# Kernel optimization log

Hardware: AMD Instinct MI355X
Metric: run time of the kernel (lower is better)

The kernel has to match this reference:

```python
"""Hybrid decoder layer stack (DEPTH layers), causal.

Per layer, each sub-layer sandwiched by RMSNorm (pre-norm on its input, post-norm on its output before the residual add):
  1) parallel token-mixing sub-layer (Griffin-style gated merge):
       one combined input projection -> [q|k|v of 3 dilated-attention head groups | u|v of spatial-gating MLP]
       A: LongNet dilated sliding-window attention, groups (128,1),(512,4),(2048,16), partial rotary,
          group outputs combined with weights proportional to their softmax denominators
       B: chunked gMLP spatial gating, chunks of 128 positions, causal lower-triangular W_s per channel group
       each branch projected to D_MODEL, merged by per-channel sigmoid gates from the normalised input, one output projection
  2) cross-attention (4 heads) into 256 memory tokens
  3) squared-ReLU MLP (4 * D_MODEL)
Inputs: x (BATCH, SEQ, D_MODEL) f32, mem (BATCH, 256, D_MODEL) f32, positions (BATCH, SEQ) int32, per-layer weights.
Output: (BATCH, SEQ, D_MODEL).
"""
import jax, jax.numpy as jnp
from jax import lax

D_MODEL = 4096
BATCH = 4
SEQ = 4096
DEPTH = 1

HEAD_DIM = 128
ATTN_GROUPS = ((128, 1), (512, 4), (2048, 16))
N_ATTN_GROUPS = len(ATTN_GROUPS)
HEADS_PER_GROUP = D_MODEL // 512
ATTN_WIDTH = HEADS_PER_GROUP * HEAD_DIM
ATTN_QKV_WIDTH = N_ATTN_GROUPS * ATTN_WIDTH
BAND_BLOCK = 128
SGU_WIDTH = D_MODEL // 2
SGU_GROUP_CH = 128
SGU_GROUPS = SGU_WIDTH // SGU_GROUP_CH
CHUNK = 128
IN_WIDTH = 3 * ATTN_QKV_WIDTH + 2 * SGU_WIDTH
ROPE_THETA = 500000.0
ROT_DIM = HEAD_DIM // 4
XA_HEADS = 4
XA_WIDTH = XA_HEADS * HEAD_DIM
N_MEM = 256
D_FF = 4 * D_MODEL
EPS = 1e-6
NEG = -1e30


def rms_norm(x, g):
    x32 = x.astype(jnp.float32)
    y = x32 * lax.rsqrt(jnp.mean(x32 * x32, axis=-1, keepdims=True) + EPS)
    return (y * g.astype(jnp.float32)).astype(x.dtype)


def layer_norm(x, g, b):
    x32 = x.astype(jnp.float32)
    mu = jnp.mean(x32, axis=-1, keepdims=True)
    var = jnp.mean(jnp.square(x32 - mu), axis=-1, keepdims=True)
    y = (x32 - mu) * lax.rsqrt(var + EPS)
    return (y * g.astype(jnp.float32) + b.astype(jnp.float32)).astype(x.dtype)


def rope_tables(positions):
    inv = ROPE_THETA ** (-jnp.arange(0, ROT_DIM, 2, dtype=jnp.float32) / ROT_DIM)
    ang = positions.astype(jnp.float32)[..., None] * inv
    return jnp.cos(ang), jnp.sin(ang)


def apply_partial_rope(t, cos, sin):
    c = cos[:, :, None, None, :].astype(t.dtype)
    s = sin[:, :, None, None, :].astype(t.dtype)
    half = ROT_DIM // 2
    t1, t2, rest = t[..., :half], t[..., half:ROT_DIM], t[..., ROT_DIM:]
    return jnp.concatenate([t1 * c - t2 * s, t2 * c + t1 * s, rest], axis=-1)


def banded_causal_attention(q, k, v, n_back):
    """Causal sliding window over a sequence: query i sees keys i-n_back..i.
    q,k,v: (N, L, H, hd) (q pre-scaled). Returns out (N, L, H, hd), lse (N, L, H) f32."""
    N, L, H, hd = q.shape
    nb = -(-L // BAND_BLOCK)
    Lp = nb * BAND_BLOCK
    pad = Lp - L
    qb = jnp.pad(q, ((0, 0), (0, pad), (0, 0), (0, 0))).reshape(N, nb, BAND_BLOCK, H, hd)
    kp = jnp.pad(k, ((0, 0), (BAND_BLOCK, pad), (0, 0), (0, 0))).reshape(N, nb + 1, BAND_BLOCK, H, hd)
    vp = jnp.pad(v, ((0, 0), (BAND_BLOCK, pad), (0, 0), (0, 0))).reshape(N, nb + 1, BAND_BLOCK, H, hd)
    kw = jnp.concatenate([kp[:, :-1], kp[:, 1:]], axis=2)
    vw = jnp.concatenate([vp[:, :-1], vp[:, 1:]], axis=2)
    qi = jnp.arange(BAND_BLOCK)[:, None]
    kj = jnp.arange(2 * BAND_BLOCK)[None, :]
    dist = qi + BAND_BLOCK - kj
    keypos = jnp.arange(nb)[:, None, None] * BAND_BLOCK - BAND_BLOCK + kj[None]
    mask = (dist >= 0)[None] & (dist <= n_back)[None] & (keypos >= 0)
    s = jnp.einsum('nbqhd,nbkhd->nbhqk', qb, kw).astype(jnp.float32)
    s = jnp.where(mask[None, :, None], s, NEG)
    lse = jax.nn.logsumexp(s, axis=-1)
    p = jnp.exp(s - lse[..., None])
    o = jnp.einsum('nbhqk,nbkhd->nbqhd', p.astype(v.dtype), vw)
    o = o.reshape(N, Lp, H, hd)[:, :L]
    lse = lse.transpose(0, 1, 3, 2).reshape(N, Lp, H)[:, :L]
    return o, lse


def dilated_causal_attention(q, k, v, window, dilation):
    """Query t attends to t, t-d, t-2d, ... down to t-window (keys gathered by stride d).
    Positions of one residue class mod d form a subsequence; in it the pattern is a causal
    window of window//d steps. q,k,v: (B, S, H, hd). Returns (B,S,H,hd), lse (B,S,H)."""
    B, S, H, hd = q.shape
    L = S // dilation

    def to_res(t):
        return t.reshape(B, L, dilation, H, hd).transpose(0, 2, 1, 3, 4).reshape(B * dilation, L, H, hd)

    o, lse = banded_causal_attention(to_res(q), to_res(k), to_res(v), window // dilation)
    o = o.reshape(B, dilation, L, H, hd).transpose(0, 2, 1, 3, 4).reshape(B, S, H, hd)
    lse = lse.reshape(B, dilation, L, H).transpose(0, 2, 1, 3).reshape(B, S, H)
    return o, lse


def setup_inputs(seed: int = 0) -> dict:
    key = jax.random.key(seed)
    ks = jax.random.split(key, 32)
    f32 = jnp.float32

    def nrm(k, shape, fan_in):
        return jax.random.normal(k, shape, f32) * (fan_in ** -0.5)

    def gain(k, shape):
        return 1.0 + 0.05 * jax.random.normal(k, shape, f32)

    x = jax.random.normal(ks[0], (BATCH, SEQ, D_MODEL), f32)
    mem = jax.random.normal(ks[1], (BATCH, N_MEM, D_MODEL), f32)
    offset = jax.random.randint(ks[2], (BATCH, 1), 0, 1024, dtype=jnp.int32)
    positions = offset + jnp.arange(SEQ, dtype=jnp.int32)[None, :]
    return {
        "x": x,
        "mem": mem,
        "positions": positions,
        "mix_pre_g": gain(ks[3], (DEPTH, D_MODEL)),
        "w_in": nrm(ks[4], (DEPTH, D_MODEL, IN_WIDTH), D_MODEL),
        "sgu_ln_g": gain(ks[5], (DEPTH, SGU_WIDTH)),
        "sgu_ln_b": 0.01 * jax.random.normal(ks[6], (DEPTH, SGU_WIDTH), f32),
        "w_spatial": nrm(ks[7], (DEPTH, SGU_GROUPS, CHUNK, CHUNK), CHUNK),
        "b_spatial": 1.0 + 0.01 * jax.random.normal(ks[8], (DEPTH, SGU_GROUPS, CHUNK), f32),
        "w_branch_a": nrm(ks[9], (DEPTH, ATTN_WIDTH, D_MODEL), ATTN_WIDTH),
        "w_branch_b": nrm(ks[10], (DEPTH, SGU_WIDTH, D_MODEL), SGU_WIDTH),
        "w_gate": nrm(ks[11], (DEPTH, D_MODEL, 2 * D_MODEL), D_MODEL),
        "b_gate": 0.01 * jax.random.normal(ks[12], (DEPTH, 2 * D_MODEL), f32),
        "w_out": nrm(ks[13], (DEPTH, D_MODEL, D_MODEL), D_MODEL),
        "mix_post_g": gain(ks[14], (DEPTH, D_MODEL)),
        "xa_pre_g": gain(ks[15], (DEPTH, D_MODEL)),
        "mem_norm_g": gain(ks[16], (DEPTH, D_MODEL)),
        "w_xq": nrm(ks[17], (DEPTH, D_MODEL, XA_WIDTH), D_MODEL),
        "w_xk": nrm(ks[18], (DEPTH, D_MODEL, XA_WIDTH), D_MODEL),
        "w_xv": nrm(ks[19], (DEPTH, D_MODEL, XA_WIDTH), D_MODEL),
        "w_xo": nrm(ks[20], (DEPTH, XA_WIDTH, D_MODEL), XA_WIDTH),
        "xa_post_g": gain(ks[21], (DEPTH, D_MODEL)),
        "mlp_pre_g": gain(ks[22], (DEPTH, D_MODEL)),
        "w_up": nrm(ks[23], (DEPTH, D_MODEL, D_FF), D_MODEL),
        "w_down": nrm(ks[24], (DEPTH, D_FF, D_MODEL), D_FF),
        "mlp_post_g": gain(ks[25], (DEPTH, D_MODEL)),
    }


def reference(x, mem, positions, mix_pre_g, w_in, sgu_ln_g, sgu_ln_b, w_spatial, b_spatial,
              w_branch_a, w_branch_b, w_gate, b_gate, w_out, mix_post_g, xa_pre_g, mem_norm_g,
              w_xq, w_xk, w_xv, w_xo, xa_post_g, mlp_pre_g, w_up, w_down, mlp_post_g):
    B, S, _ = x.shape
    M = mem.shape[1]
    dt = x.dtype
    scale = HEAD_DIM ** -0.5
    cos, sin = rope_tables(positions)
    causal_tri = jnp.tril(jnp.ones((CHUNK, CHUNK), dtype=dt))

    for l in range(DEPTH):
        h = rms_norm(x, mix_pre_g[l])
        proj = h @ w_in[l]
        q_all, k_all, v_all, u_b, v_b = jnp.split(
            proj, [ATTN_QKV_WIDTH, 2 * ATTN_QKV_WIDTH, 3 * ATTN_QKV_WIDTH,
                   3 * ATTN_QKV_WIDTH + SGU_WIDTH], axis=-1)
        gshape = (B, S, N_ATTN_GROUPS, HEADS_PER_GROUP, HEAD_DIM)
        q_all = apply_partial_rope(q_all.reshape(gshape), cos, sin) * jnp.asarray(scale, dt)
        k_all = apply_partial_rope(k_all.reshape(gshape), cos, sin)
        v_all = v_all.reshape(gshape)

        outs, lses = [], []
        for g, (window, dilation) in enumerate(ATTN_GROUPS):
            o, lse = dilated_causal_attention(q_all[:, :, g], k_all[:, :, g], v_all[:, :, g],
                                              window, dilation)
            outs.append(o)
            lses.append(lse)
        alpha = jax.nn.softmax(jnp.stack(lses, axis=0), axis=0)
        y_a = jnp.sum(alpha[..., None] * jnp.stack(outs, axis=0).astype(jnp.float32), axis=0)
        y_a = y_a.astype(dt).reshape(B, S, ATTN_WIDTH)

        u_b = jax.nn.gelu(u_b)
        v_b = layer_norm(jax.nn.gelu(v_b), sgu_ln_g[l], sgu_ln_b[l])
        vc = v_b.reshape(B, S // CHUNK, CHUNK, SGU_GROUPS, SGU_GROUP_CH)
        ws = w_spatial[l] * causal_tri
        mixed = jnp.einsum('gij,bnjgc->bnigc', ws, vc) + b_spatial[l].T[None, None, :, :, None]
        y_b = u_b * mixed.reshape(B, S, SGU_WIDTH)

        gates = jax.nn.sigmoid(h @ w_gate[l] + b_gate[l])
        g_a, g_b = jnp.split(gates, 2, axis=-1)
        merged = g_a * (y_a @ w_branch_a[l]) + g_b * (y_b @ w_branch_b[l])
        x = x + rms_norm(merged @ w_out[l], mix_post_g[l])

        h = rms_norm(x, xa_pre_g[l])
        m = rms_norm(mem, mem_norm_g[l])
        q = (h @ w_xq[l]).reshape(B, S, XA_HEADS, HEAD_DIM) * jnp.asarray(scale, dt)
        k = (m @ w_xk[l]).reshape(B, M, XA_HEADS, HEAD_DIM)
        v = (m @ w_xv[l]).reshape(B, M, XA_HEADS, HEAD_DIM)
        p = jax.nn.softmax(jnp.einsum('bshd,bmhd->bhsm', q, k).astype(jnp.float32), axis=-1)
        o = jnp.einsum('bhsm,bmhd->bshd', p.astype(dt), v).reshape(B, S, XA_WIDTH)
        x = x + rms_norm(o @ w_xo[l], xa_post_g[l])

        h = rms_norm(x, mlp_pre_g[l])
        a = jnp.square(jax.nn.relu(h @ w_up[l]))
        x = x + rms_norm(a @ w_down[l], mlp_post_g[l])
    return x
```

## Files before the change

### kernel.hip

```cpp
#include <hip/hip_runtime.h>
#include <cstdio>
#include <cstdint>
namespace pg8 {
#define PG8_LAS __attribute__((address_space(3)))
typedef unsigned short bf16_t;
typedef short bf16x8 __attribute__((ext_vector_type(8)));
typedef float f32x4 __attribute__((ext_vector_type(4)));
typedef unsigned u32x4 __attribute__((ext_vector_type(4)));
constexpr int BM = 256, BK = 64, HALF = 128, HTB = HALF * BK * 2  , STAGE_BYTES = 8 * HTB, NXCD = 8, WGM = 8;

__host__ __device__ __forceinline__ int lds_byte(int r, int c) { const int st = (r >> 4) * 2 + (c >> 5), rr = r & 15, cc = c & 31, ob = rr * 64 + cc * 2; return st * 1024 + (ob ^ (((ob >> 9) & 1) << 5)); }
__host__ __device__ __forceinline__ void stage_rc(int b, int& R, int& C) { const int st = b / 1024, sb = b % 1024, swz = sb ^ (((sb >> 9) & 1) << 5); R = (st >> 1) * 16 + swz / 64; C = (st & 1) * 32 + (swz % 64) / 2; }
__host__ __device__ __forceinline__ int perm32(int rho) { const int n = rho >> 4, i = rho & 15; return 8 * (i >> 2) + 4 * n + (i & 3); }

struct Unit { int pm, pn; };
struct Gemm { const bf16_t* A; const bf16_t* Bt; int M, N, K; };

struct StaticOrder {
    int nM, nN, nwg, G, c;
    __host__ __device__ void init(int M, int N, int G_, int c_) { nM = M / BM; nN = N / BM; nwg = nM * nN; G = G_; c = c_; }
    __host__ __device__ bool next(int i, Unit& u) const {
        const long L = (long)i * G + c; if (L >= nwg) return false;
        int wgid = (int)L; { const int q = nwg / NXCD, r = nwg % NXCD, xcd = wgid % NXCD, off = wgid / NXCD; wgid = (xcd < r ? xcd * (q + 1) : r * (q + 1) + (xcd - r) * q) + off; }
        const int nig = WGM * nN, gid = wgid / nig, fm = gid * WGM, gsz = (nM - fm) < WGM ? (nM - fm) : WGM;
// ... 64 lines not shown
    static constexpr bool PERM = true, AFTER_DRAIN = false, HAS_MID = true;
    const bf16_t* G; bf16_t* MG; int tmid;
    __device__ __forceinline__ void mid(f32x4 (&acc)[2][2][4][2], const Unit& u, int wr, int wc, int fr, int fq) const {
        const int row0 = u.pm * BM + wr * 64 + fr, col0 = u.pn * BM + wc * 32 + 8 * fq;
        size_t off0 = (size_t)row0 * 8192 + col0; asm volatile("" : "+v"(off0));
#pragma unroll
        for (int ai = 0; ai < 2; ++ai)
#pragma unroll
            for (int m = 0; m < 4; ++m) { const bf16_t* gp = G + off0 + (size_t)(ai * HALF + m * 16) * 8192;
#pragma unroll
                for (int bj = 0; bj < 2; ++bj) { f32x4 a0, a1, b0, b1; unpack8(*(const u32x4*)(gp + bj * HALF), a0, a1); unpack8(*(const u32x4*)(gp + 4096 + bj * HALF), b0, b1);
#pragma unroll
                    for (int e = 0; e < 4; ++e) { a0[e] *= __builtin_amdgcn_rcpf(fmaxf(b0[e], 1e-20f)); a1[e] *= __builtin_amdgcn_rcpf(fmaxf(b1[e], 1e-20f)); }
                    acc[ai][bj][m][0] *= a0; acc[ai][bj][m][1] *= a1; }
                asm volatile("" ::: "memory"); }
    }
    __device__ __forceinline__ void operator()(const f32x4 (&acc)[2][2][4][2], const Unit& u, int wr, int wc, int fr, int fq) const {
        const int row0 = u.pm * BM + wr * 64 + fr, col0 = u.pn * BM + wc * 32 + 8 * fq;
#pragma unroll
        for (int ai = 0; ai < 2; ++ai)
#pragma unroll
            for (int m = 0; m < 4; ++m) { const size_t row = (size_t)(row0 + ai * HALF + m * 16);
#pragma unroll
                for (int bj = 0; bj < 2; ++bj) { f32x4 b0, b1; unpack8(*(const u32x4*)(G + row * 8192 + 4096 + col0 + bj * HALF), b0, b1);
                    b0 = __builtin_elementwise_max(b0, (f32x4){1e-20f, 1e-20f, 1e-20f, 1e-20f}); b1 = __builtin_elementwise_max(b1, (f32x4){1e-20f, 1e-20f, 1e-20f, 1e-20f});
                    *(u32x4*)(MG + row * 4096 + col0 + bj * HALF) = pack8(acc[ai][bj][m][0] * b0, acc[ai][bj][m][1] * b1); } }
    }
};
struct EpiProj {
    static constexpr bool PERM = true, AFTER_DRAIN = false, HAS_MID = false;
    bf16_t *Q, *K, *V, *U, *VB, *G; const float* rope; const float* bgate; float* lnstat;
    __device__ __forceinline__ void operator()(const f32x4 (&acc)[2][2][4][2], const Unit& u, int wr, int wc, int fr, int fq) const {
        const int pn = u.pn, row0 = u.pm * BM + wr * 64 + fr, lc0 = wc * 32 + 8 * fq;
        const int t12 = pn % 12, grp = t12 >> 2, sh = 2 * grp, hd0 = (t12 & 3) * 2;
        if (pn < 24) {
            bf16_t* base = pn < 12 ? Q : K; const float sgn = (fq & 2) ? 1.f : -1.f;
#pragma unroll
            for (int ai = 0; ai < 2; ++ai)
#pragma unroll
                for (int m = 0; m < 4; ++m) { const size_t row = (size_t)(row0 + ai * HALF + m * 16); const int tt = (int)row & 4095, slot = (tt & ((1 << sh) - 1)) * (4096 >> sh) + (tt >> sh);
                    bf16_t* rowp = base + ((((row >> 12) * 3 + grp) * 8 + hd0) * 4096 + slot) * 128 + lc0;
                    f32x4 c0 = {0.f, 0.f, 0.f, 0.f}, c1 = c0, s0 = c0, s1 = c0;
                    if (wc == 0) { const float* rp = rope + row * 32 + 8 * (fq & 1); c0 = *(const f32x4*)rp; c1 = *(const f32x4*)(rp + 4); s0 = *(const f32x4*)(rp + 16); s1 = *(const f32x4*)(rp + 20); }
#pragma unroll
                    for (int bj = 0; bj < 2; ++bj) { f32x4 v0 = acc[ai][bj][m][0], v1 = acc[ai][bj][m][1];
                        if (wc == 0) { f32x4 p0, p1;
#pragma unroll
                            for (int e = 0; e < 4; ++e) { p0[e] = __shfl_xor(v0[e], 32); p1[e] = __shfl_xor(v1[e], 32); }
                            v0 = v0 * c0 + (p0 * s0) * sgn; v1 = v1 * c1 + (p1 * s1) * sgn; }
                        *(u32x4*)(rowp + (size_t)bj * 4096 * 128) = pack8(v0, v1); } }
        } else if (pn < 36) {
#pragma unroll
            for (int ai = 0; ai < 2; ++ai)
#pragma unroll
                for (int m = 0; m < 4; ++m) { const size_t row = (size_t)(row0 + ai * HALF + m * 16); const int tt = (int)row & 4095, slot = (tt & ((1 << sh) - 1)) * (4096 >> sh) + (tt >> sh);
                    bf16_t* rowp = V + ((((row >> 12) * 3 + grp) * 8 + hd0) * 4096 + slot) * 128 + lc0;
#pragma unroll
                    for (int bj = 0; bj < 2; ++bj) *(u32x4*)(rowp + (size_t)bj * 4096 * 128) = pack8(acc[ai][bj][m][0], acc[ai][bj][m][1]); }
        } else if (pn < 44) {
            const int colt = (pn - 36) * BM + lc0;
#pragma unroll
            for (int ai = 0; ai < 2; ++ai)
#pragma unroll
                for (int m = 0; m < 4; ++m) { bf16_t* rowp = U + (size_t)(row0 + ai * HALF + m * 16) * 2048 + colt;
#pragma unroll
                    for (int bj = 0; bj < 2; ++bj) *(u32x4*)(rowp + bj * HALF) = pack8(gelu4(acc[ai][bj][m][0]), gelu4(acc[ai][bj][m][1])); }
        } else if (pn < 52) {
            const int colt = (pn - 44) * BM + lc0;
#pragma unroll
            for (int ai = 0; ai < 2; ++ai)
#pragma unroll
                for (int m = 0; m < 4; ++m) { const size_t row = (size_t)(row0 + ai * HALF + m * 16); bf16_t* rowp = VB + row * 2048 + colt; float s = 0.f, q = 0.f;
#pragma unroll
                    for (int bj = 0; bj < 2; ++bj) { const f32x4 v0 = gelu4(acc[ai][bj][m][0]), v1 = gelu4(acc[ai][bj][m][1]);
                        s += hsum4(v0) + hsum4(v1); q += hsum4(v0 * v0) + hsum4(v1 * v1); *(u32x4*)(rowp + bj * HALF) = pack8(v0, v1); }
                    s += __shfl_xor(s, 16); s += __shfl_xor(s, 32); q += __shfl_xor(q, 16); q += __shfl_xor(q, 32);
                    if (fq == 0) *(f32x2*)(lnstat + (row * 32 + (pn - 44) * 4 + wc) * 2) = (f32x2){s, q}; }
        } else {
            const int colt = (pn - 52) * BM + lc0;
            f32x4 bv[2][2];
#pragma unroll
            for (int bj = 0; bj < 2; ++bj) { bv[bj][0] = *(const f32x4*)(bgate + colt + bj * HALF); bv[bj][1] = *(const f32x4*)(bgate + colt + bj * HALF + 4); }
#pragma unroll
            for (int ai = 0; ai < 2; ++ai)
#pragma unroll
                for (int m = 0; m < 4; ++m) { bf16_t* rowp = G + (size_t)(row0 + ai * HALF + m * 16) * 8192 + colt;
#pragma unroll
                    for (int bj = 0; bj < 2; ++bj) *(u32x4*)(rowp + bj * HALF) = pack8(sigm4(acc[ai][bj][m][0] + bv[bj][0]), sigm4(acc[ai][bj][m][1] + bv[bj][1])); }
        }
    }
};
// ... 131 lines not shown
constexpr int XAW = 512, NMEM = 256, MROWS = BATCH * NMEM, DFF = 16384;
constexpr float EPS = 1e-6f;

constexpr size_t MiB = 1u << 20;
constexpr size_t WS_CTL = 0, CTL_ZERO_BYTES = 1 * MiB;
constexpr size_t WS_ROPE = 1 * MiB;
constexpr size_t WS_LNST = 3 * MiB;
constexpr size_t WS_SSQ = 7 * MiB;
constexpr size_t WS_LSE = 11 * MiB;
constexpr size_t WS_WSP = 13 * MiB;
constexpr size_t WS_WING = 16 * MiB;
constexpr size_t WS_WA = 184 * MiB;
constexpr size_t WS_WOUT = 208 * MiB;
constexpr size_t WS_WXQ = 240 * MiB;
constexpr size_t WS_WKV = 244 * MiB;
constexpr size_t WS_WXO = 252 * MiB;
constexpr size_t WS_H = 256 * MiB;
constexpr size_t WS_Q = 384 * MiB, WS_K = 480 * MiB, WS_V = 576 * MiB;
constexpr size_t WS_U = 672 * MiB, WS_VB = 736 * MiB;
constexpr size_t WS_G = 800 * MiB;
constexpr size_t WS_MRG = 1056 * MiB;
constexpr size_t WS_OG = 1056 * MiB;
constexpr size_t WS_KVX = 1216 * MiB;
constexpr size_t WS_MB = 1218 * MiB;
constexpr size_t WS_T = 384 * MiB;
constexpr size_t WS_QX = 512 * MiB, WS_OX = 528 * MiB;
constexpr size_t WS_A = 384 * MiB;
constexpr size_t WS_WUP = 896 * MiB;
constexpr size_t WS_WDN = 1024 * MiB;
constexpr size_t WS_YAB = 16 * MiB;
constexpr size_t WS_T3 = 256 * MiB;
constexpr size_t WS_XB = 16 * MiB;
constexpr size_t WS_END = 1226 * MiB;
constexpr int CW_TMO = 0, CW_CODE = 1, CW_BAR = 4096;

constexpr int RING_OFF = 0, RING_BYTES = 131072;
constexpr int ATT_KSTR = 272;
constexpr int ATT_K_OFF = 0, ATT_V_OFF = 256 * ATT_KSTR, ATT_END = ATT_V_OFF + 272 * ATT_KSTR;
constexpr int MISC_OFF = 144384, LDS_BYTES = 147456;
static_assert(ATT_END <= MISC_OFF && MISC_OFF + 128 <= LDS_BYTES, "LDS map");

#define GAS __attribute__((address_space(1)))
#define LAS __attribute__((address_space(3)))
typedef unsigned short bf16;
typedef unsigned v4u __attribute__((ext_vector_type(4)));
typedef unsigned v2u __attribute__((ext_vector_type(2)));
typedef float f32x4 __attribute__((ext_vector_type(4)));
typedef float f32x2 __attribute__((ext_vector_type(2)));
typedef short bf16x8 __attribute__((ext_vector_type(8)));
typedef short s16x4 __attribute__((ext_vector_type(4)));
typedef GAS unsigned gu32;
#define RLX_AGENT __ATOMIC_RELAXED, __HIP_MEMORY_SCOPE_AGENT
#define LDS_WAIT() asm volatile("s_waitcnt lgkmcnt(0)" ::: "memory")
#define VM_WAIT() asm volatile("s_waitcnt vmcnt(0)" ::: "memory")
__device__ __forceinline__ unsigned f2bf(float f) { unsigned u = __builtin_bit_cast(unsigned, f); return (u + 0x7fffu + ((u >> 16) & 1u)) >> 16; }
__device__ __forceinline__ unsigned pk2(float lo, float hi) { return f2bf(lo) | (f2bf(hi) << 16); }
__device__ __forceinline__ float bflo(unsigned w) { return __uint_as_float(w << 16); }
__device__ __forceinline__ float bfhi(unsigned w) { return __uint_as_float(w & 0xffff0000u); }

#define XB_TMO      128
#define XB_XCNT(j)  (256  + 64 * (j))
#define XB_XSUB(j)  (1280 + 64 * (j))
#define XB_XGEN(j)  (2304 + 64 * (j))
#define XB_TOP      3328
#define XB_TOPGEN   3392
#define XCD_BAR_WORDS 3456
#define XB_SPIN_CAP (1u << 18)
// ... 169 lines not shown
    float mx = sc[0][0];
#pragma unroll
    for (int T = 0; T < NT; ++T)
#pragma unroll
        for (int r = 0; r < 4; ++r) mx = fmaxf(mx, sc[T][r]);
    mx = fmaxf(mx, __shfl_xor(mx, 16)); mx = fmaxf(mx, __shfl_xor(mx, 32));
    const float mL = mx * ATT_C2; float l = 0.f;
#pragma unroll
    for (int T = 0; T < NT; ++T)
#pragma unroll
        for (int r = 0; r < 4; ++r) { const float p = __builtin_amdgcn_exp2f(sc[T][r] * ATT_C2 - mL); sc[T][r] = p; l += p; }
    l += __shfl_xor(l, 16); l += __shfl_xor(l, 32);
    constexpr int NKS = (NT + 1) / 2;
    f32x4 oa[8];
#pragma unroll
    for (int c = 0; c < 8; ++c) oa[c] = (f32x4){0.f, 0.f, 0.f, 0.f};
    const LAS unsigned char* vb = Vimg + (4 * fq + (fr >> 2)) * ATT_KSTR + 8 * (fr & 3);
#pragma unroll
    for (int ks = 0; ks < NKS; ++ks) { const int vr0 = (krow0 + rot + 32 * ks) & 255, vr1 = (krow0 + rot + 32 * ks + 16) & 255;
        v4u pw; pw.x = cvtpk(sc[2 * ks][0], sc[2 * ks][1]); pw.y = cvtpk(sc[2 * ks][2], sc[2 * ks][3]);
        if (2 * ks + 1 < NT) { pw.z = cvtpk(sc[2 * ks + 1 < NT ? 2 * ks + 1 : 0][0], sc[2 * ks + 1 < NT ? 2 * ks + 1 : 0][1]); pw.w = cvtpk(sc[2 * ks + 1 < NT ? 2 * ks + 1 : 0][2], sc[2 * ks + 1 < NT ? 2 * ks + 1 : 0][3]); }
        else { pw.z = 0u; pw.w = 0u; }
        const bf16x8 pf = __builtin_bit_cast(bf16x8, pw);
#pragma unroll
        for (int c = 0; c < 8; ++c) { const s16x4 lo = vtr(vb + vr0 * ATT_KSTR + 32 * c), hi = vtr(vb + vr1 * ATT_KSTR + 32 * c);
            const bf16x8 vf = __builtin_shufflevector(lo, hi, 0, 1, 2, 3, 4, 5, 6, 7);
            oa[c] = __builtin_amdgcn_mfma_f32_16x16x32_bf16(vf, pf, oa[c], 0, 0, 0); }
    }
    const float rl = 1.0f / l;
#pragma unroll
    for (int c = 0; c < 8; ++c) { v2u o; o.x = cvtpk(oa[c][0] * rl, oa[c][1] * rl); o.y = cvtpk(oa[c][2] * rl, oa[c][3] * rl); *(GAS v2u*)(orow + 16 * c + 4 * fq) = o; }
    if (lse_out && fq == 0) *lse_out = mx * ATT_SCALE + __logf(l);
}
struct SaUnit { int g, d, qb, h; size_t tok0, slab; };
__device__ __forceinline__ SaUnit sa_unit(int i, int per, int G, int bx) {
    int c, h;
    if (per > 0) { c = (bx >> 3) * per + i; h = bx & 7; } else { const int idx = bx + i * G; c = idx >> 3; h = idx & 7; }
    SaUnit u; u.g = c >> 7; const int cc = c & 127, sh = 2 * u.g, nblk = 32 >> sh; u.d = 1 << sh;
    u.qb = cc % nblk; const int t1 = cc / nblk, r = t1 % u.d, b = t1 / u.d; u.h = h;
    u.tok0 = (size_t)b * SEQ + r; u.slab = ((((size_t)b * 3 + u.g) * 8 + h) * 4096 + (size_t)r * (4096 >> sh)) * 128; return u;
}
__device__ __forceinline__ void sa_issue(v4u (&stK)[8], v4u (&stV)[8], const bf16* K, const bf16* V, const SaUnit& u, bool shared, int tid) {
    const size_t gs = 128; const int pb = 128 * (u.qb - 1) + (tid >> 4); const int fix = u.qb == 0 ? 128 : 0;
    const size_t base = u.slab + (tid & 15) * 8;
    if (!shared) {
#pragma unroll
        for (int it = 0; it < 4; ++it) { const size_t off = base + (size_t)(pb + 32 * it + fix) * gs; stK[it] = *(const GAS v4u*)(K + off); stV[it] = *(const GAS v4u*)(V + off); } }
#pragma unroll
    for (int it = 4; it < 8; ++it) { const size_t off = base + (size_t)(pb + 32 * it) * gs; stK[it] = *(const GAS v4u*)(K + off); stV[it] = *(const GAS v4u*)(V + off); }
}
__device__ __forceinline__ void sa_write(const v4u (&stK)[8], const v4u (&stV)[8], LAS unsigned char* Kimg, LAS unsigned char* Vimg, bool shared, int rot, int tid) {
    if (!shared) {
#pragma unroll
        for (int it = 0; it < 4; ++it) { const int o = ((((tid >> 4) + 32 * it) + rot) & 255) * ATT_KSTR + (tid & 15) * 16; *(LAS v4u*)(Kimg + o) = stK[it]; *(LAS v4u*)(Vimg + o) = stV[it]; } }
#pragma unroll
    for (int it = 4; it < 8; ++it) { const int o = ((((tid >> 4) + 32 * it) + rot) & 255) * ATT_KSTR + (tid & 15) * 16; *(LAS v4u*)(Kimg + o) = stK[it]; *(LAS v4u*)(Vimg + o) = stV[it]; }
}
__device__ __forceinline__ void self_attn_stream(Frame& F, const bf16* Q, const bf16* K, const bf16* V, bf16* OG, float* LSE) {
    LAS unsigned char* Kimg = F.lds + ATT_K_OFF; LAS unsigned char* Vimg = F.lds + ATT_V_OFF;
    const int bx = (int)blockIdx.x, G = F.G, per = (G % 8 == 0 && 3072 % G == 0) ? 3072 / G : 0, n = per ? per : (3072 - bx + G - 1) / G;
    if (n <= 0) return;
    v4u stK[8], stV[8]; SaUnit u = sa_unit(0, per, G, bx); bool shared = false; int rot = 0;
    size_t tok = u.tok0 + (size_t)(128 * u.qb + 16 * F.wave + (F.lane & 15)) * u.d;
    bf16x8 qn[4]; att_q(qn, Q + u.slab + (size_t)(128 * u.qb + 16 * F.wave + (F.lane & 15)) * 128, F.lane);
    sa_issue(stK, stV, K, V, u, false, F.tid);
    for (int i = 0; i < n; ++i) {
        sa_write(stK, stV, Kimg, Vimg, shared, rot, F.tid);
        __syncthreads();
        bf16x8 qf[4];
#pragma unroll
        for (int s = 0; s < 4; ++s) qf[s] = qn[s];
        const int kmin = u.qb == 0 ? 128 : 0, crot = rot; bf16* orow = OG + ((size_t)u.g * M + tok) * AW + u.h * 128; float* lse = LSE + ((size_t)u.g * M + tok) * 8 + u.h;
        const bool more = i + 1 < n;
        if (more) { const SaUnit nu = sa_unit(i + 1, per, G, bx);
            shared = (nu.g == u.g) && (nu.tok0 == u.tok0) && (nu.h == u.h) && (nu.qb == u.qb + 1);
            rot = shared ? (rot ^ 128) : 0; u = nu;
            tok = u.tok0 + (size_t)(128 * u.qb + 16 * F.wave + (F.lane & 15)) * u.d;
            sa_issue(stK, stV, K, V, u, shared, F.tid); att_q(qn, Q + u.slab + (size_t)(128 * u.qb + 16 * F.wave + (F.lane & 15)) * 128, F.lane); }
        att_core<9, true>(Kimg, Vimg, 16 * F.wave, kmin, crot, qf, orow, lse, F.lane);
        __syncthreads();
    }
}
__device__ __forceinline__ void cross_attn_stream(Frame& F, const bf16* QX, const bf16* KVX, bf16* OX) {
    LAS unsigned char* Kimg = F.lds + ATT_K_OFF; LAS unsigned char* Vimg = F.lds + ATT_V_OFF;
    const int per = (512 % F.G == 0) ? 512 / F.G : 0;
    const int n = per ? per : (512 - (int)blockIdx.x + F.G - 1) / F.G; int loaded = -1;
    for (int i = 0; i < n; ++i) { const int idx = per ? (int)blockIdx.x * per + i : (int)blockIdx.x + i * F.G; if (idx >= 512) break;
        const int qblk = idx & 31, bh = idx >> 5, h = bh & 3, b = bh >> 2;
        if (bh != loaded) { if (loaded >= 0) __syncthreads();
            const size_t off = (size_t)b * NMEM * 1024 + h * 128;
            v4u stK[8], stV[8]; att_issue<256>(stK, KVX + off, 1024, F.tid); att_issue<256>(stV, KVX + off + 512, 1024, F.tid);
            att_write<256>(stK, Kimg, 0, F.tid); att_write<256>(stV, Vimg, 0, F.tid);
            __syncthreads(); loaded = bh; }
        const size_t tok = (size_t)b * SEQ + 128 * qblk + 16 * F.wave + (F.lane & 15);
        bf16x8 qf[4]; att_q(qf, QX + tok * XAW + h * 128, F.lane);
        att_core<16, false>(Kimg, Vimg, 0, 0, 0, qf, OX + tok * XAW + h * 128, nullptr, F.lane);
    }
    __syncthreads();
}
__device__ __forceinline__ void sgu_unit(Frame& F, int idx, const bf16* U, bf16* YB, const bf16* VB, const float* lnstat, const float* lng, const float* lnb, const bf16* WSP, const float* bsp) {
    const int g = idx & 15, cn = idx >> 4, C0 = g * 128; const size_t tok0 = (size_t)cn * 128;
    LAS unsigned char* img = F.lds; LAS f32x2* stat = (LAS f32x2*)(F.lds + 40960);
    if (F.tid < 128) { const float* sp = lnstat + (tok0 + F.tid) * 64; float s = 0.f, q = 0.f;
#pragma unroll
        for (int k = 0; k < 16; ++k) { const f32x4 v = *(const GAS f32x4*)(sp + 4 * k); s += v.x + v.z; q += v.y + v.w; }
        const float mu = s * (1.f / 2048.f), var = q * (1.f / 2048.f) - mu * mu; stat[F.tid] = (f32x2){mu, 1.0f / sqrtf(var + EPS)}; }
    __syncthreads();
    { const int ch = F.tid & 15; const float* gp = lng + C0 + 8 * ch; const float* bp = lnb + C0 + 8 * ch;
      const f32x4 g0 = *(const GAS f32x4*)gp, g1 = *(const GAS f32x4*)(gp + 4), b0 = *(const GAS f32x4*)bp, b1 = *(const GAS f32x4*)(bp + 4);
      v4u raw[4];
#pragma unroll
// ... 67 lines not shown
            for (int c = 0; c < 8; ++c) { const s16x4 lo = vtr(vb + (32 * s) * ATT_KSTR + 32 * c), hi = vtr(vb + (32 * s + 4) * ATT_KSTR + 32 * c);
                const bf16x8 vf = __builtin_shufflevector(lo, hi, 0, 1, 2, 3, 4, 5, 6, 7);
                acc[c] = __builtin_amdgcn_mfma_f32_16x16x32_bf16(vf, wf[s], acc[c], 0, 0, 0); } } }
#pragma unroll
        for (int c = 0; c < 8; ++c) { v2u o;
            o.x = cvtpk(bflo(uw[c].x) * (acc[c][0] + bias), bfhi(uw[c].x) * (acc[c][1] + bias)); o.y = cvtpk(bflo(uw[c].y) * (acc[c][2] + bias), bfhi(uw[c].y) * (acc[c][3] + bias));
            *(GAS v2u*)(yrow + 16 * c) = o; }
        __syncthreads();
    }
}

struct ConvJob { const float* W; bf16* WT; int K, N, row_off, ldk, koff, item; };
__device__ __forceinline__ void conv_load(f32x4 (&v)[16], const ConvJob& j, int lane) {
    const int nblk = j.N >> 6, kb = j.item / nblk, nb = j.item - kb * nblk;
    const float* src = j.W + (size_t)(64 * kb + (lane >> 4)) * j.N + 64 * nb + 4 * (lane & 15); const size_t st = (size_t)4 * j.N;
#pragma unroll
    for (int i = 0; i < 16; ++i) v[i] = *(const GAS f32x4*)(src + i * st);
}
__device__ __forceinline__ unsigned cvt2(float lo, float hi) { typedef float f2_t __attribute__((ext_vector_type(2))); typedef __bf16 b2_t __attribute__((ext_vector_type(2))); const f2_t v = {lo, hi}; return __builtin_bit_cast(unsigned, __builtin_convertvector(v, b2_t)); }
__device__ __forceinline__ void conv_to_lds(const f32x4 (&v)[16], LAS unsigned char* scr, int lane) {
#pragma unroll
    for (int i = 0; i < 16; ++i) { v2u o; o.x = cvt2(v[i].x, v[i].y); o.y = cvt2(v[i].z, v[i].w); *(LAS v2u*)(scr + ((lane >> 4) + 4 * i) * 144 + 8 * (lane & 15)) = o; }
}
__device__ __forceinline__ void conv_store(const ConvJob& j, const LAS unsigned char* scr, int lane) {
    const int nblk = j.N >> 6, kb = j.item / nblk, nb = j.item - kb * nblk, i16 = lane & 15, fq = lane >> 4;
    const LAS unsigned char* rb = scr + (8 * fq + (i16 >> 2)) * 144 + 8 * (i16 & 3);
    bf16* dst = j.WT + (size_t)(j.row_off + 64 * nb + i16) * j.ldk + j.koff + 64 * kb + 8 * fq;
#pragma unroll
    for (int jj = 0; jj < 8; ++jj) { const int nb16 = jj & 3, kh = jj >> 2;
        const s16x4 lo = vtr(rb + (32 * kh) * 144 + 32 * nb16), hi = vtr(rb + (32 * kh + 4) * 144 + 32 * nb16);
        const bf16x8 o = __builtin_shufflevector(lo, hi, 0, 1, 2, 3, 4, 5, 6, 7);
        *(GAS bf16x8*)(dst + (size_t)(16 * nb16) * j.ldk + 32 * kh) = o; }
}
#define CONV_STREAM(LO_, HI_, GW_, NGW_, DECODE_) do { \
        LAS unsigned char* scr_ = F.lds + RING_OFF + F.wave * 16384; f32x4 cv_[16]; ConvJob cur_, nxt_; int it_ = (LO_) + (GW_); bool have_ = it_ < (HI_); \
        if (have_) { DECODE_(it_, cur_); conv_load(cv_, cur_, F.lane); } \
        while (have_) { \
            conv_to_lds(cv_, scr_, F.lane); \
            const int itn_ = it_ + (NGW_); const bool more_ = itn_ < (HI_); \
            if (more_) { DECODE_(itn_, nxt_); conv_load(cv_, nxt_, F.lane); } \
            asm volatile("s_waitcnt lgkmcnt(0)" ::: "memory"); \
            conv_store(cur_, scr_, F.lane); \
            asm volatile("s_waitcnt lgkmcnt(0)" ::: "memory"); \
            cur_ = nxt_; it_ = itn_; have_ = more_; } \
    } while (0)

struct Args { const float* in[26]; float* out; unsigned char* ws; int ph_lo, ph_hi, li, pad; };
constexpr float ROPE_INV[16] = {1.0f, 0.44036659598350525f, 0.1939227432012558f, 0.08539710193872452f, 0.03760603070259094f, 0.01656043902039528f, 0.007292664609849453f, 0.0032114458736032248f,
    0.0014142135623842478f, 0.000622772378847003f, 0.00027424818836152554f, 0.00012076973507646471f, 5.318296098266728e-05f, 2.34199997066753e-05f, 1.0313386155758053e-05f, 4.541670477919979e-06f};

__global__ void __launch_bounds__(NWAVES * 64, 2) skel_fwd(Args args) {
    extern __shared__ __attribute__((aligned(16))) unsigned char lds[];
    Frame F;
    F.lds = (LAS unsigned char*)lds;
    F.MISC = (volatile LAS unsigned*)(F.lds + MISC_OFF);
    F.tid = threadIdx.x; F.lane = F.tid & 63; F.wave = __builtin_amdgcn_readfirstlane(F.tid >> 6);
    F.G = gridDim.x; { const int bx = blockIdx.x; F.vcu = (F.G % 8 == 0) ? (bx % 8) * (F.G / 8) + bx / 8 : bx; }
    unsigned char* ws = args.ws; F.ws = ws;
    F.ctl = (gu32*)(ws + WS_CTL);
    const float* x = args.in[0]; const float* mem = args.in[1]; const int* positions = (const int*)args.in[2]; const float* mix_pre_g = args.in[3]; const float* w_in = args.in[4];
    const float* sgu_ln_g = args.in[5]; const float* sgu_ln_b = args.in[6]; const float* w_spatial = args.in[7]; const float* b_spatial = args.in[8];
    const float* w_branch_a = args.in[9]; const float* w_branch_b = args.in[10]; const float* w_gate = args.in[11]; const float* b_gate = args.in[12]; const float* w_out = args.in[13];
    const float* mix_post_g = args.in[14]; const float* xa_pre_g = args.in[15]; const float* mem_norm_g = args.in[16];
    const float* w_xq = args.in[17]; const float* w_xk = args.in[18]; const float* w_xv = args.in[19]; const float* w_xo = args.in[20];
    const float* xa_post_g = args.in[21]; const float* mlp_pre_g = args.in[22]; const float* w_up = args.in[23]; const float* w_down = args.in[24]; const float* mlp_post_g = args.in[25];
    float* out = args.out;
    float* ROPE = (float*)(ws + WS_ROPE); float* LNST = (float*)(ws + WS_LNST); float* SSQ = (float*)(ws + WS_SSQ); float* LSE = (float*)(ws + WS_LSE);
    bf16* WSP = (bf16*)(ws + WS_WSP); bf16* WING = (bf16*)(ws + WS_WING); bf16* WAB = (bf16*)(ws + WS_WA); bf16* WOUT = (bf16*)(ws + WS_WOUT);
    bf16* WXQ = (bf16*)(ws + WS_WXQ); bf16* WKV = (bf16*)(ws + WS_WKV); bf16* WXO = (bf16*)(ws + WS_WXO); bf16* WUP = (bf16*)(ws + WS_WUP); bf16* WDN = (bf16*)(ws + WS_WDN);
    bf16* H = (bf16*)(ws + WS_H); bf16* Qb = (bf16*)(ws + WS_Q); bf16* Kb = (bf16*)(ws + WS_K); bf16* Vb = (bf16*)(ws + WS_V); bf16* Ub = (bf16*)(ws + WS_U); bf16* VBb = (bf16*)(ws + WS_VB);
    bf16* Gb = (bf16*)(ws + WS_G); bf16* MRG = (bf16*)(ws + WS_MRG); bf16* OG = (bf16*)(ws + WS_OG); bf16* KVX = (bf16*)(ws + WS_KVX); bf16* MB = (bf16*)(ws + WS_MB);
    bf16* T = (bf16*)(ws + WS_T); bf16* QX = (bf16*)(ws + WS_QX); bf16* OX = (bf16*)(ws + WS_OX); bf16* Ab = (bf16*)(ws + WS_A); bf16* T3 = (bf16*)(ws + WS_T3); bf16* XB = (bf16*)(ws + WS_XB); bf16* YAB = (bf16*)(ws + WS_YAB); constexpr int YABW = AW + SGW;

    for (int u = F.tid; u < (LDS_BYTES - MISC_OFF) / 4; u += NWAVES * 64) ((LAS unsigned*)(F.lds + MISC_OFF))[u] = 0u;
    __syncthreads();
#if MK_PER_PHASE
#define GRID_BAR() do { } while (0)
#else
    XcdBarrier bar = xcd_barrier_post((unsigned*)(F.ctl + CW_BAR) + args.li * XCD_BAR_WORDS, F.MISC + 8);
#define GRID_BAR() xcd_barrier(bar)
#endif
    const int lo = args.ph_lo, hi = args.ph_hi;
#define IN(k) (lo <= (k) && (k) < hi)
#define BOTH(k) (IN(k) && IN((k) + 1))
    const int gw = F.vcu * NWAVES + F.wave, NGW = F.G * NWAVES, bx = (int)blockIdx.x;
    const int gtid = bx * (NWAVES * 64) + F.tid, NGT = F.G * NWAVES * 64;
    constexpr int I_UP = 64 * (DFF / 64), I_DN = (DFF / 64) * (DM / 64), P7_BUSY = 144, CONV_PER_WAVE = 18;
    const int conv_early = (F.G > P7_BUSY) ? (((F.G - P7_BUSY) * NWAVES * CONV_PER_WAVE < I_UP + I_DN) ? (F.G - P7_BUSY) * NWAVES * CONV_PER_WAVE : I_UP + I_DN) : 0;

    if (IN(0)) {
        constexpr int I_IN = 64 * (INW / 64), I_G = 64 * (GW / 64), I_A = 16 * 64, I_B = 32 * 64, I_O = 64 * 64, I_XQ = 64 * 8, I_XO = 8 * 64;
        constexpr int NITEMS = I_IN + I_G + I_A + I_B + I_O + 3 * I_XQ + I_XO;
#define P0_DECODE(r_, J) do { int r = (r_); \
            if (r < I_IN) { J = ConvJob{w_in, WING, DM, INW, 0, DM, 0, r}; break; } r -= I_IN; \
            if (r < I_G) { J = ConvJob{w_gate, WING, DM, GW, INW, DM, 0, r}; break; } r -= I_G; \
            if (r < I_A) { J = ConvJob{w_branch_a, WAB, AW, DM, 0, AW + SGW, 0, r}; break; } r -= I_A; \
            if (r < I_B) { J = ConvJob{w_branch_b, WAB, SGW, DM, 0, AW + SGW, AW, r}; break; } r -= I_B; \
            if (r < I_O) { J = ConvJob{w_out, WOUT, DM, DM, 0, DM, 0, r}; break; } r -= I_O; \
            if (r < I_XQ) { J = ConvJob{w_xq, WXQ, DM, XAW, 0, DM, 0, r}; break; } r -= I_XQ; \
            if (r < I_XQ) { J = ConvJob{w_xk, WKV, DM, XAW, 0, DM, 0, r}; break; } r -= I_XQ; \
            if (r < I_XQ) { J = ConvJob{w_xv, WKV, DM, XAW, XAW, DM, 0, r}; break; } r -= I_XQ; \
            J = ConvJob{w_xo, WXO, XAW, DM, 0, XAW, 0, r}; } while (0)
        CONV_STREAM(0, NITEMS, gw, NGW, P0_DECODE);
#undef P0_DECODE
        for (int m = gw; m < M; m += NGW) rms_row_to_bf16(x + (size_t)m * DM, mix_pre_g, H + (size_t)m * DM, F.lane);
        for (int m = gw; m < MROWS; m += NGW) rms_row_to_bf16(mem + (size_t)m * DM, mem_norm_g, MB + (size_t)m * DM, F.lane);
        for (int i = gtid; i < M * 16; i += NGT) { const int tok = i >> 4, k = i & 15; const float ang = (float)positions[tok] * ROPE_INV[k]; float sn, cs; sincos_d(ang, sn, cs);
            ROPE[(size_t)tok * 32 + k] = cs; ROPE[(size_t)tok * 32 + 16 + k] = sn; }
        for (int i = gtid; i < 16 * 128 * 128; i += NGT) { const int jj = i & 127, ii = (i >> 7) & 127; WSP[i] = (bf16)(jj <= ii ? f2bf(w_spatial[i]) : 0u); }
        if (BOTH(0)) GRID_BAR();
    }
    if (IN(1)) {
        pg8::Gemm g{H, WING, M, NPROJ, DM}; pg8::StaticOrder S; S.init(M, NPROJ, F.G, bx);
        pg8::EpiProj E{Qb, Kb, Vb, Ub, VBb, Gb, ROPE, b_gate, LNST};
        pg8::gemm_phase<pg8::EpiProj, pg8::StaticOrder, PG8_ALIGN, PG8_SP2>(F.lds + RING_OFF, g, S, E);
        if (BOTH(1)) GRID_BAR();
    }
    if (IN(2)) {
        for (int i = F.tid; i < 16 * ATT_KSTR / 4; i += NWAVES * 64) ((LAS unsigned*)(F.lds + ATT_V_OFF + 256 * ATT_KSTR))[i] = 0u;
        __syncthreads();
        self_attn_stream(F, Qb, Kb, Vb, OG, LSE);
        { const int per = (2048 % F.G == 0) ? 2048 / F.G : 0;
          if (per == 1 || per == 2 || per == 4 || per == 8 || per == 16) sgu_stream(F, per, Ub, YAB, VBb, LNST, sgu_ln_g, sgu_ln_b, WSP, b_spatial);
          else for (int idx = bx; idx < 2048; idx += F.G) sgu_unit(F, idx, Ub, YAB, VBb, LNST, sgu_ln_g, sgu_ln_b, WSP, b_spatial); }
        if (BOTH(2)) GRID_BAR();
    }
    if (IN(3)) {
        for (int i = gtid; i < M * 8 * 16; i += NGT) { const int ch = i & 15, hh = (i >> 4) & 7; const size_t tok = (size_t)(i >> 7);
            const float l0 = LSE[tok * 8 + hh], l1 = LSE[((size_t)M + tok) * 8 + hh], l2 = LSE[((size_t)2 * M + tok) * 8 + hh];
            const float mx = fmaxf(l0, fmaxf(l1, l2)); float e0 = __expf(l0 - mx), e1 = __expf(l1 - mx), e2 = __expf(l2 - mx); const float inv = 1.0f / (e0 + e1 + e2); e0 *= inv; e1 *= inv; e2 *= inv;
            const size_t o = tok * AW + hh * 128 + ch * 8;
            const v4u a = *(const GAS v4u*)(OG + o), b = *(const GAS v4u*)(OG + (size_t)M * AW + o), c = *(const GAS v4u*)(OG + (size_t)2 * M * AW + o); v4u y;
            y.x = pk2(e0 * bflo(a.x) + e1 * bflo(b.x) + e2 * bflo(c.x), e0 * bfhi(a.x) + e1 * bfhi(b.x) + e2 * bfhi(c.x));
            y.y = pk2(e0 * bflo(a.y) + e1 * bflo(b.y) + e2 * bflo(c.y), e0 * bfhi(a.y) + e1 * bfhi(b.y) + e2 * bfhi(c.y));
            y.z = pk2(e0 * bflo(a.z) + e1 * bflo(b.z) + e2 * bflo(c.z), e0 * bfhi(a.z) + e1 * bfhi(b.z) + e2 * bfhi(c.z));
            y.w = pk2(e0 * bflo(a.w) + e1 * bflo(b.w) + e2 * bflo(c.w), e0 * bfhi(a.w) + e1 * bfhi(b.w) + e2 * bfhi(c.w));
            *(GAS v4u*)(YAB + tok * YABW + hh * 128 + ch * 8) = y; }
        if (BOTH(3)) GRID_BAR();
    }
    if (IN(4)) {
        pg8::Gemm g{YAB, WAB, M, DM, YABW}; pg8::StaticOrder S; S.init(M, DM, F.G, bx); pg8::EpiMerge E{Gb, MRG, AW / pg8::BK};
        pg8::gemm_phase<pg8::EpiMerge, pg8::StaticOrder, PG8_ALIGN, PG8_SP2>(F.lds + RING_OFF, g, S, E);
        if (BOTH(4)) GRID_BAR();
    }
    if (IN(5)) {
        pg8::Gemm g{MRG, WOUT, M, DM, DM}; pg8::StaticOrder S; S.init(M, DM, F.G, bx); pg8::EpiNorm E{T, DM, SSQ};
        pg8::gemm_phase<pg8::EpiNorm, pg8::StaticOrder, PG8_ALIGN, PG8_SP2>(F.lds + RING_OFF, g, S, E);
        if (BOTH(5)) GRID_BAR();
    }
    if (IN(6)) {
        for (int m = gw; m < M; m += NGW) row_norm_res<false, true>(x + (size_t)m * DM, T + (size_t)m * DM, SSQ + (size_t)m * 64, mix_post_g, xa_pre_g, XB + (size_t)m * DM, H + (size_t)m * DM, F.lane);
#define P6_DECODE(r_, J) do { const int r = (r_); if (r < I_UP) J = ConvJob{w_up, WUP, DM, DFF, 0, DM, 0, r}; else J = ConvJob{w_down, WDN, DFF, DM, 0, DFF, 0, r - I_UP}; } while (0)
        CONV_STREAM(conv_early, I_UP + I_DN, gw, NGW, P6_DECODE);
        if (BOTH(6)) GRID_BAR();
    }
    if (IN(7)) {
        if (bx < 128) { pg8::Gemm g{H, WXQ, M, XAW, DM}; pg8::SmallOrder S; S.init(M, XAW, 0, bx); pg8::EpiPlain E{QX, XAW};
            pg8::gemm_phase<pg8::EpiPlain, pg8::SmallOrder, false, PG8_SP2>(F.lds + RING_OFF, g, S, E); }
        else if (bx < P7_BUSY) { pg8::Gemm g{MB, WKV, MROWS, 2 * XAW, DM}; pg8::SmallOrder S; S.init(MROWS, 2 * XAW, 128, bx); pg8::EpiPlain E{KVX, 2 * XAW};
            pg8::gemm_phase<pg8::EpiPlain, pg8::SmallOrder, false, PG8_SP2>(F.lds + RING_OFF, g, S, E); }
        else { const int cgw = (bx - P7_BUSY) * NWAVES + F.wave, cngw = (F.G - P7_BUSY) * NWAVES;
            CONV_STREAM(0, conv_early, cgw, cngw, P6_DECODE); }
#undef P6_DECODE
        if (BOTH(7)) GRID_BAR();
    }
    if (IN(8)) {
        cross_attn_stream(F, QX, KVX, OX);
        if (BOTH(8)) GRID_BAR();
    }
    if (IN(9)) {
        pg8::Gemm g{OX, WXO, M, DM, XAW}; pg8::StaticOrder S; S.init(M, DM, F.G, bx); pg8::EpiNorm E{T, DM, SSQ};
        pg8::gemm_phase<pg8::EpiNorm, pg8::StaticOrder, PG8_ALIGN, PG8_SP2>(F.lds + RING_OFF, g, S, E);
        if (BOTH(9)) GRID_BAR();
    }
    if (IN(10)) {
        for (int m = gw; m < M; m += NGW) row_norm_res<true, true>(XB + (size_t)m * DM, T + (size_t)m * DM, SSQ + (size_t)m * 64, xa_post_g, mlp_pre_g, XB + (size_t)m * DM, H + (size_t)m * DM, F.lane);
        if (BOTH(10)) GRID_BAR();
    }
    if (IN(11)) {
        pg8::Gemm g{H, WUP, M, DFF, DM}; pg8::StaticOrder S; S.init(M, DFF, F.G, bx); pg8::EpiRelu2 E{Ab, DFF};
        pg8::gemm_phase<pg8::EpiRelu2, pg8::StaticOrder, PG8_ALIGN, PG8_SP2>(F.lds + RING_OFF, g, S, E);
        if (BOTH(11)) GRID_BAR();
    }
    if (IN(12)) {
        pg8::Gemm g{Ab, WDN, M, DM, DFF}; pg8::StaticOrder S; S.init(M, DM, F.G, bx); pg8::EpiNorm E{T3, DM, SSQ};
        pg8::gemm_phase<pg8::EpiNorm, pg8::StaticOrder, PG8_ALIGN, PG8_SP2>(F.lds + RING_OFF, g, S, E);
        if (BOTH(12)) GRID_BAR();
    }
    if (IN(13)) {
        for (int m = gw; m < M; m += NGW) row_norm_res<true, false>(XB + (size_t)m * DM, T3 + (size_t)m * DM, SSQ + (size_t)m * 64, mlp_post_g, nullptr, out + (size_t)m * DM, nullptr, F.lane);
    }
#undef IN
#undef BOTH
}

// ... 35 lines not shown
```

Baseline: 7.528 ms.

## Use dynamic atomic tickets for weight conversion and revert QKV to row-major layout

Weight-conversion streaming now hands out work through global atomic ticket counters per workgroup instead of a static wave-strided assignment, prefetching the next ticket while the current item is processed. The aim is to balance load across workgroups that finish earlier phases at different times. Separately, the projection epilogue writes Q/K/V row-major (stride 3072) instead of the dilated slab layout, and self-attention loads use strided token addressing. This adds an atomic and extra barriers per round, gives up the contiguous slab reads in attention, and depends on the ticket counters being zeroed before each launch.

Measured after the change: 7.466 ms. About the same (-0.8%).

```diff
diff --git a/kernel.hip b/kernel.hip
--- a/kernel.hip
+++ b/kernel.hip
@@ -120,14 +120,12 @@
     bf16_t *Q, *K, *V, *U, *VB, *G; const float* rope; const float* bgate; float* lnstat;
     __device__ __forceinline__ void operator()(const f32x4 (&acc)[2][2][4][2], const Unit& u, int wr, int wc, int fr, int fq) const {
         const int pn = u.pn, row0 = u.pm * BM + wr * 64 + fr, lc0 = wc * 32 + 8 * fq;
-        const int t12 = pn % 12, grp = t12 >> 2, sh = 2 * grp, hd0 = (t12 & 3) * 2;
         if (pn < 24) {
-            bf16_t* base = pn < 12 ? Q : K; const float sgn = (fq & 2) ? 1.f : -1.f;
+            bf16_t* base = pn < 12 ? Q : K; const int colt = (pn < 12 ? pn : pn - 12) * BM + lc0; const float sgn = (fq & 2) ? 1.f : -1.f;
 #pragma unroll
             for (int ai = 0; ai < 2; ++ai)
 #pragma unroll
-                for (int m = 0; m < 4; ++m) { const size_t row = (size_t)(row0 + ai * HALF + m * 16); const int tt = (int)row & 4095, slot = (tt & ((1 << sh) - 1)) * (4096 >> sh) + (tt >> sh);
-                    bf16_t* rowp = base + ((((row >> 12) * 3 + grp) * 8 + hd0) * 4096 + slot) * 128 + lc0;
+                for (int m = 0; m < 4; ++m) { const size_t row = (size_t)(row0 + ai * HALF + m * 16); bf16_t* rowp = base + row * 3072 + colt;
                     f32x4 c0 = {0.f, 0.f, 0.f, 0.f}, c1 = c0, s0 = c0, s1 = c0;
                     if (wc == 0) { const float* rp = rope + row * 32 + 8 * (fq & 1); c0 = *(const f32x4*)rp; c1 = *(const f32x4*)(rp + 4); s0 = *(const f32x4*)(rp + 16); s1 = *(const f32x4*)(rp + 20); }
 #pragma unroll
@@ -136,15 +134,15 @@
 #pragma unroll
                             for (int e = 0; e < 4; ++e) { p0[e] = __shfl_xor(v0[e], 32); p1[e] = __shfl_xor(v1[e], 32); }
                             v0 = v0 * c0 + (p0 * s0) * sgn; v1 = v1 * c1 + (p1 * s1) * sgn; }
-                        *(u32x4*)(rowp + (size_t)bj * 4096 * 128) = pack8(v0, v1); } }
+                        *(u32x4*)(rowp + bj * HALF) = pack8(v0, v1); } }
         } else if (pn < 36) {
+            const int colt = (pn - 24) * BM + lc0;
 #pragma unroll
             for (int ai = 0; ai < 2; ++ai)
 #pragma unroll
-                for (int m = 0; m < 4; ++m) { const size_t row = (size_t)(row0 + ai * HALF + m * 16); const int tt = (int)row & 4095, slot = (tt & ((1 << sh) - 1)) * (4096 >> sh) + (tt >> sh);
-                    bf16_t* rowp = V + ((((row >> 12) * 3 + grp) * 8 + hd0) * 4096 + slot) * 128 + lc0;
-#pragma unroll
-                    for (int bj = 0; bj < 2; ++bj) *(u32x4*)(rowp + (size_t)bj * 4096 * 128) = pack8(acc[ai][bj][m][0], acc[ai][bj][m][1]); }
+                for (int m = 0; m < 4; ++m) { bf16_t* rowp = V + (size_t)(row0 + ai * HALF + m * 16) * 3072 + colt;
+#pragma unroll
+                    for (int bj = 0; bj < 2; ++bj) *(u32x4*)(rowp + bj * HALF) = pack8(acc[ai][bj][m][0], acc[ai][bj][m][1]); }
         } else if (pn < 44) {
             const int colt = (pn - 36) * BM + lc0;
 #pragma unroll
@@ -342,7 +340,7 @@
 constexpr size_t WS_T3 = 256 * MiB;
 constexpr size_t WS_XB = 16 * MiB;
 constexpr size_t WS_END = 1226 * MiB;
-constexpr int CW_TMO = 0, CW_CODE = 1, CW_BAR = 4096;
+constexpr int CW_TMO = 0, CW_CODE = 1, CW_BAR = 4096, CW_TICKET = 16384;
 
 constexpr int RING_OFF = 0, RING_BYTES = 131072;
 constexpr int ATT_KSTR = 272;
@@ -578,17 +576,17 @@
     for (int c = 0; c < 8; ++c) { v2u o; o.x = cvtpk(oa[c][0] * rl, oa[c][1] * rl); o.y = cvtpk(oa[c][2] * rl, oa[c][3] * rl); *(GAS v2u*)(orow + 16 * c + 4 * fq) = o; }
     if (lse_out && fq == 0) *lse_out = mx * ATT_SCALE + __logf(l);
 }
-struct SaUnit { int g, d, qb, h; size_t tok0, slab; };
+struct SaUnit { int g, d, qb, h; size_t tok0, col; };
 __device__ __forceinline__ SaUnit sa_unit(int i, int per, int G, int bx) {
     int c, h;
     if (per > 0) { c = (bx >> 3) * per + i; h = bx & 7; } else { const int idx = bx + i * G; c = idx >> 3; h = idx & 7; }
     SaUnit u; u.g = c >> 7; const int cc = c & 127, sh = 2 * u.g, nblk = 32 >> sh; u.d = 1 << sh;
     u.qb = cc % nblk; const int t1 = cc / nblk, r = t1 % u.d, b = t1 / u.d; u.h = h;
-    u.tok0 = (size_t)b * SEQ + r; u.slab = ((((size_t)b * 3 + u.g) * 8 + h) * 4096 + (size_t)r * (4096 >> sh)) * 128; return u;
+    u.tok0 = (size_t)b * SEQ + r; u.col = (size_t)u.g * 1024 + h * 128; return u;
 }
 __device__ __forceinline__ void sa_issue(v4u (&stK)[8], v4u (&stV)[8], const bf16* K, const bf16* V, const SaUnit& u, bool shared, int tid) {
-    const size_t gs = 128; const int pb = 128 * (u.qb - 1) + (tid >> 4); const int fix = u.qb == 0 ? 128 : 0;
-    const size_t base = u.slab + (tid & 15) * 8;
+    const size_t gs = (size_t)u.d * QKVW; const int pb = 128 * (u.qb - 1) + (tid >> 4); const int fix = u.qb == 0 ? 128 : 0;
+    const size_t base = u.tok0 * QKVW + u.col + (tid & 15) * 8;
     if (!shared) {
 #pragma unroll
         for (int it = 0; it < 4; ++it) { const size_t off = base + (size_t)(pb + 32 * it + fix) * gs; stK[it] = *(const GAS v4u*)(K + off); stV[it] = *(const GAS v4u*)(V + off); } }
@@ -608,7 +606,7 @@
     if (n <= 0) return;
     v4u stK[8], stV[8]; SaUnit u = sa_unit(0, per, G, bx); bool shared = false; int rot = 0;
     size_t tok = u.tok0 + (size_t)(128 * u.qb + 16 * F.wave + (F.lane & 15)) * u.d;
-    bf16x8 qn[4]; att_q(qn, Q + u.slab + (size_t)(128 * u.qb + 16 * F.wave + (F.lane & 15)) * 128, F.lane);
+    bf16x8 qn[4]; att_q(qn, Q + tok * QKVW + u.col, F.lane);
     sa_issue(stK, stV, K, V, u, false, F.tid);
     for (int i = 0; i < n; ++i) {
         sa_write(stK, stV, Kimg, Vimg, shared, rot, F.tid);
@@ -622,7 +620,7 @@
             shared = (nu.g == u.g) && (nu.tok0 == u.tok0) && (nu.h == u.h) && (nu.qb == u.qb + 1);
             rot = shared ? (rot ^ 128) : 0; u = nu;
             tok = u.tok0 + (size_t)(128 * u.qb + 16 * F.wave + (F.lane & 15)) * u.d;
-            sa_issue(stK, stV, K, V, u, shared, F.tid); att_q(qn, Q + u.slab + (size_t)(128 * u.qb + 16 * F.wave + (F.lane & 15)) * 128, F.lane); }
+            sa_issue(stK, stV, K, V, u, shared, F.tid); att_q(qn, Q + tok * QKVW + u.col, F.lane); }
         att_core<9, true>(Kimg, Vimg, 16 * F.wave, kmin, crot, qf, orow, lse, F.lane);
         __syncthreads();
     }
@@ -756,17 +754,25 @@
         const bf16x8 o = __builtin_shufflevector(lo, hi, 0, 1, 2, 3, 4, 5, 6, 7);
         *(GAS bf16x8*)(dst + (size_t)(16 * nb16) * j.ldk + 32 * kh) = o; }
 }
-#define CONV_STREAM(LO_, HI_, GW_, NGW_, DECODE_) do { \
-        LAS unsigned char* scr_ = F.lds + RING_OFF + F.wave * 16384; f32x4 cv_[16]; ConvJob cur_, nxt_; int it_ = (LO_) + (GW_); bool have_ = it_ < (HI_); \
+#define CONV_STREAM(LO_, HI_, CTR_, DECODE_) do { \
+        LAS unsigned char* scr_ = F.lds + RING_OFF + F.wave * 16384; volatile LAS unsigned* tkL_ = (volatile LAS unsigned*)(F.lds + MISC_OFF + 64); \
+        f32x4 cv_[16]; ConvJob cur_, nxt_; unsigned tv_ = 0u; int rnd_ = 0; \
+        if (F.tid == 0) { tkL_[0] = __hip_atomic_fetch_add((CTR_), 1u, __ATOMIC_RELAXED, __HIP_MEMORY_SCOPE_AGENT); tkL_[1] = __hip_atomic_fetch_add((CTR_), 1u, __ATOMIC_RELAXED, __HIP_MEMORY_SCOPE_AGENT); } \
+        __syncthreads(); \
+        int tc_ = (int)tkL_[0], tn_ = (int)tkL_[1]; \
+        __syncthreads(); \
+        int it_ = (LO_) + 8 * tc_ + F.wave; bool have_ = it_ < (HI_); \
         if (have_) { DECODE_(it_, cur_); conv_load(cv_, cur_, F.lane); } \
-        while (have_) { \
-            conv_to_lds(cv_, scr_, F.lane); \
-            const int itn_ = it_ + (NGW_); const bool more_ = itn_ < (HI_); \
+        while ((LO_) + 8 * tc_ < (HI_)) { \
+            if (F.tid == 0) tv_ = __hip_atomic_fetch_add((CTR_), 1u, __ATOMIC_RELAXED, __HIP_MEMORY_SCOPE_AGENT); \
+            if (have_) conv_to_lds(cv_, scr_, F.lane); \
+            const int itn_ = (LO_) + 8 * tn_ + F.wave; const bool more_ = itn_ < (HI_); \
             if (more_) { DECODE_(itn_, nxt_); conv_load(cv_, nxt_, F.lane); } \
-            asm volatile("s_waitcnt lgkmcnt(0)" ::: "memory"); \
-            conv_store(cur_, scr_, F.lane); \
-            asm volatile("s_waitcnt lgkmcnt(0)" ::: "memory"); \
-            cur_ = nxt_; it_ = itn_; have_ = more_; } \
+            if (have_) { asm volatile("s_waitcnt lgkmcnt(0)" ::: "memory"); conv_store(cur_, scr_, F.lane); asm volatile("s_waitcnt lgkmcnt(0)" ::: "memory"); } \
+            if (F.tid == 0) tkL_[rnd_ & 1] = tv_; \
+            __syncthreads(); \
+            tc_ = tn_; tn_ = (int)tkL_[rnd_ & 1]; cur_ = nxt_; have_ = more_; ++rnd_; } \
+        __syncthreads(); \
     } while (0)
 
 struct Args { const float* in[26]; float* out; unsigned char* ws; int ph_lo, ph_hi, li, pad; };
@@ -825,10 +831,11 @@
             if (r < I_XQ) { J = ConvJob{w_xk, WKV, DM, XAW, 0, DM, 0, r}; break; } r -= I_XQ; \
             if (r < I_XQ) { J = ConvJob{w_xv, WKV, DM, XAW, XAW, DM, 0, r}; break; } r -= I_XQ; \
             J = ConvJob{w_xo, WXO, XAW, DM, 0, XAW, 0, r}; } while (0)
-        CONV_STREAM(0, NITEMS, gw, NGW, P0_DECODE);
-#undef P0_DECODE
         for (int m = gw; m < M; m += NGW) rms_row_to_bf16(x + (size_t)m * DM, mix_pre_g, H + (size_t)m * DM, F.lane);
         for (int m = gw; m < MROWS; m += NGW) rms_row_to_bf16(mem + (size_t)m * DM, mem_norm_g, MB + (size_t)m * DM, F.lane);
+        __syncthreads();
+        CONV_STREAM(0, NITEMS, F.ctl + CW_TICKET, P0_DECODE);
+#undef P0_DECODE
         for (int i = gtid; i < M * 16; i += NGT) { const int tok = i >> 4, k = i & 15; const float ang = (float)positions[tok] * ROPE_INV[k]; float sn, cs; sincos_d(ang, sn, cs);
             ROPE[(size_t)tok * 32 + k] = cs; ROPE[(size_t)tok * 32 + 16 + k] = sn; }
         for (int i = gtid; i < 16 * 128 * 128; i += NGT) { const int jj = i & 127, ii = (i >> 7) & 127; WSP[i] = (bf16)(jj <= ii ? f2bf(w_spatial[i]) : 0u); }
@@ -875,7 +882,8 @@
     if (IN(6)) {
         for (int m = gw; m < M; m += NGW) row_norm_res<false, true>(x + (size_t)m * DM, T + (size_t)m * DM, SSQ + (size_t)m * 64, mix_post_g, xa_pre_g, XB + (size_t)m * DM, H + (size_t)m * DM, F.lane);
 #define P6_DECODE(r_, J) do { const int r = (r_); if (r < I_UP) J = ConvJob{w_up, WUP, DM, DFF, 0, DM, 0, r}; else J = ConvJob{w_down, WDN, DFF, DM, 0, DFF, 0, r - I_UP}; } while (0)
-        CONV_STREAM(conv_early, I_UP + I_DN, gw, NGW, P6_DECODE);
+        __syncthreads();
+        CONV_STREAM(conv_early, I_UP + I_DN, F.ctl + CW_TICKET + 64, P6_DECODE);
         if (BOTH(6)) GRID_BAR();
     }
     if (IN(7)) {
@@ -883,8 +891,7 @@
             pg8::gemm_phase<pg8::EpiPlain, pg8::SmallOrder, false, PG8_SP2>(F.lds + RING_OFF, g, S, E); }
         else if (bx < P7_BUSY) { pg8::Gemm g{MB, WKV, MROWS, 2 * XAW, DM}; pg8::SmallOrder S; S.init(MROWS, 2 * XAW, 128, bx); pg8::EpiPlain E{KVX, 2 * XAW};
             pg8::gemm_phase<pg8::EpiPlain, pg8::SmallOrder, false, PG8_SP2>(F.lds + RING_OFF, g, S, E); }
-        else { const int cgw = (bx - P7_BUSY) * NWAVES + F.wave, cngw = (F.G - P7_BUSY) * NWAVES;
-            CONV_STREAM(0, conv_early, cgw, cngw, P6_DECODE); }
+        else { CONV_STREAM(0, conv_early, F.ctl + CW_TICKET + 128, P6_DECODE); }
 #undef P6_DECODE
         if (BOTH(7)) GRID_BAR();
     }
```
